# Kernel optimization log

Measured on AMD Instinct MI355X. Metric: run time of the kernel, lower is better.

## Reference

```python
"""Hybrid bidirectional encoder layer.

Each layer: macaron half-step SwiGLU FFN -> parallel token-mixing sub-layer
(differential attention branch + bidirectional multi-scale retention branch,
both fed by one combined input projection, each projected to D_MODEL, merged by
per-channel sigmoid gates computed from the normalised input, then one output
projection) -> macaron half-step SwiGLU FFN. Every sub-layer is pre-RMSNorm and
adaLN-modulated (shift, scale, residual gate) by the per-sequence vector c.

Inputs:  x (BATCH, SEQ, D_MODEL) f32, c (BATCH, D_MODEL) f32,
         positions (BATCH, SEQ) int32, per-layer parameters stacked on a
         leading DEPTH axis.
Output:  (BATCH, SEQ, D_MODEL)
"""
import math
import jax
import jax.numpy as jnp
from jax import lax
import numpy as np

D_MODEL = 1024
BATCH = 8
SEQ = 2048
DEPTH = 1

DA_HEADS = 4
DA_HEAD_DIM = 64
DA_V_DIM = 2 * DA_HEAD_DIM
RET_HEADS = 4
RET_QK_DIM = 64
RET_V_DIM = 128
RET_CHUNK = 128
Q_BLOCK = 128
D_FF = 2816
ROPE_THETA = 10000.0
EPS = 1e-6
N_MOD = 9

DA_QK_W = DA_HEADS * 2 * DA_HEAD_DIM
DA_V_W = DA_HEADS * DA_V_DIM
RET_QK_W = RET_HEADS * RET_QK_DIM
RET_V_W = RET_HEADS * RET_V_DIM
IN_SPLITS = (DA_QK_W, DA_QK_W, DA_V_W, RET_QK_W, RET_QK_W, RET_V_W, RET_V_W, D_MODEL, D_MODEL)
IN_WIDTH = 2 * DA_QK_W + DA_V_W + 2 * RET_QK_W + 2 * RET_V_W + 2 * D_MODEL


def rmsnorm(x, g):
    xf = x.astype(jnp.float32)
    y = xf * lax.rsqrt(jnp.mean(xf * xf, axis=-1, keepdims=True) + EPS)
    return (y * g.astype(jnp.float32)).astype(x.dtype)


def rope_half(x, pos):
    d = x.shape[-1]
    inv = 1.0 / (ROPE_THETA ** (jnp.arange(0, d, 2, dtype=jnp.float32) / d))
    ang = pos.astype(jnp.float32)[..., None] * inv
    cos = jnp.cos(ang)[:, :, None, :]
    sin = jnp.sin(ang)[:, :, None, :]
    xf = x.astype(jnp.float32)
    x1, x2 = xf[..., : d // 2], xf[..., d // 2:]
    return jnp.concatenate([x1 * cos - x2 * sin, x2 * cos + x1 * sin], axis=-1).astype(x.dtype)


def retnet_rotate(x, pos):
    d = x.shape[-1]
    angle = 1.0 / (ROPE_THETA ** jnp.linspace(0.0, 1.0, d // 2, dtype=jnp.float32))
    ang = pos.astype(jnp.float32)[..., None] * angle
    cos = jnp.cos(ang)[:, :, None, :]
    sin = jnp.sin(ang)[:, :, None, :]
    xf = x.astype(jnp.float32)
    xe, xo = xf[..., 0::2], xf[..., 1::2]
    out = jnp.stack([xe * cos - xo * sin, xo * cos + xe * sin], axis=-1)
    return out.reshape(x.shape).astype(x.dtype)


def swiglu(h, w1, w3, w2):
    return (jax.nn.silu(h @ w1) * (h @ w3)) @ w2


def diff_attention(q, k, v, lam):
    b, nh, _, s, d = q.shape
    nq = s // Q_BLOCK
    scale = d ** -0.5
    qb = q.reshape(b, nh, 2, nq, Q_BLOCK, d).transpose(3, 0, 1, 2, 4, 5)

    def block(qblk):
        sc = jnp.einsum('bhmqd,bhmkd->bhmqk', qblk, k).astype(jnp.float32) * scale
        p = jax.nn.softmax(sc, axis=-1)
        w = p[:, :, 0] - lam * p[:, :, 1]
        return jnp.einsum('bhqk,bhkv->bhqv', w.astype(v.dtype), v)

    o = lax.map(block, qb)
    return o.transpose(1, 0, 3, 2, 4).reshape(b, s, nh, v.shape[-1])


def retention_chunkwise(q, k, v, log_gamma):
    b, nh, s, dk = q.shape
    dv = v.shape[-1]
    n = s // RET_CHUNK
    qc = q.reshape(b, nh, n, RET_CHUNK, dk)
    kc = k.reshape(b, nh, n, RET_CHUNK, dk)
    vc = v.reshape(b, nh, n, RET_CHUNK, dv)
    idx = jnp.arange(RET_CHUNK, dtype=jnp.float32)
    rel = idx[:, None] - idx[None, :]
    lower = rel >= 0
    lg = log_gamma[:, None, None]
    dmat = jnp.where(lower[None], jnp.exp(jnp.where(lower, rel, 0.0)[None] * lg), 0.0)
    scores = jnp.einsum('bhncd,bhnjd->bhncj', qc, kc) * dmat[None, :, None]
    intra = jnp.einsum('bhncj,bhnje->bhnce', scores, vc)
    zeta = jnp.exp((RET_CHUNK - 1.0 - idx)[None, :] * log_gamma[:, None])
    xi = jnp.exp((idx + 1.0)[None, :] * log_gamma[:, None])
    kv = jnp.einsum('bhnjd,bhnje->nbhde', kc * zeta[None, :, None, :, None], vc)
    chunk_decay = jnp.exp(RET_CHUNK * log_gamma)[None, :, None, None]

    def step(state, kv_n):
        return state * chunk_decay + kv_n, state

    _, r_prev = lax.scan(step, jnp.zeros((b, nh, dk, dv), jnp.float32), kv)
    cross = jnp.einsum('bhncd,nbhde->bhnce', qc * xi[None, :, None, :, None], r_prev)
    return (intra + cross).reshape(b, nh, s, dv)


def token_mixing(h, positions, w_in, b_merge, da_q_gain, da_k_gain, lq1, lk1, lq2, lk2,
                 da_subln, ret_decay_f, ret_decay_b, ret_norm, w_branch_a, w_branch_r,
                 w_out, lam_init):
    b, s, _ = h.shape
    z = h @ w_in
    split_idx = [int(i) for i in np.cumsum(IN_SPLITS)[:-1]]
    qa, ka, va, qr, kr, vr, ret_gate, merge_a, merge_r = jnp.split(z, split_idx, axis=-1)

    qa = rope_half(rmsnorm(qa.reshape(b, s, DA_HEADS * 2, DA_HEAD_DIM), da_q_gain), positions)
    ka = rope_half(rmsnorm(ka.reshape(b, s, DA_HEADS * 2, DA_HEAD_DIM), da_k_gain), positions)
    qa = qa.reshape(b, s, DA_HEADS, 2, DA_HEAD_DIM).transpose(0, 2, 3, 1, 4)
    ka = ka.reshape(b, s, DA_HEADS, 2, DA_HEAD_DIM).transpose(0, 2, 3, 1, 4)
    va = va.reshape(b, s, DA_HEADS, DA_V_DIM).transpose(0, 2, 1, 3)
    f32 = jnp.float32
    lam = (jnp.exp(jnp.sum(lq1.astype(f32) * lk1.astype(f32)))
           - jnp.exp(jnp.sum(lq2.astype(f32) * lk2.astype(f32))) + lam_init)
    oa = diff_attention(qa, ka, va, lam)
    oa = (rmsnorm(oa, da_subln) * (1.0 - lam_init)).reshape(b, s, DA_V_W)

    qr = retnet_rotate(qr.reshape(b, s, RET_HEADS, RET_QK_DIM), positions)
    kr = retnet_rotate(kr.reshape(b, s, RET_HEADS, RET_QK_DIM), positions) * (RET_QK_DIM ** -0.5)
    qr = qr.astype(f32).transpose(0, 2, 1, 3)
    kr = kr.astype(f32).transpose(0, 2, 1, 3)
    vr = vr.reshape(b, s, RET_HEADS, RET_V_DIM).astype(f32).transpose(0, 2, 1, 3)
    lg_f = jax.nn.log_sigmoid(ret_decay_f.astype(f32))
    lg_b = jax.nn.log_sigmoid(ret_decay_b.astype(f32))
    y_f = retention_chunkwise(qr, kr, vr, lg_f)
    y_b = jnp.flip(retention_chunkwise(jnp.flip(qr, 2), jnp.flip(kr, 2), jnp.flip(vr, 2), lg_b), 2)
    y = (y_f + y_b).transpose(0, 2, 1, 3).astype(h.dtype)
    y = rmsnorm(y, ret_norm).reshape(b, s, RET_V_W) * jax.nn.silu(ret_gate)

    p_a = oa @ w_branch_a
    p_r = y @ w_branch_r
    merged = (jax.nn.sigmoid(merge_a + b_merge[0]) * p_a
              + jax.nn.sigmoid(merge_r + b_merge[1]) * p_r)
    return merged @ w_out


def setup_inputs(seed: int = 0) -> dict:
    key = jax.random.key(seed)
    ks = jax.random.split(key, 32)
    f32 = jnp.float32
    L = DEPTH
    D = D_MODEL

    def nrm(k, shape, scale):
        return jax.random.normal(k, shape, f32) * scale

    def gain(k, shape):
        return 1.0 + 0.05 * jax.random.normal(k, shape, f32)

    base_logit = jnp.log(2.0 ** (5.0 + jnp.arange(RET_HEADS, dtype=f32)) - 1.0)
    offset = jax.random.randint(ks[2], (BATCH, 1), 0, 1024, dtype=jnp.int32)
    positions = jnp.arange(SEQ, dtype=jnp.int32)[None, :] + offset
    return {
        'x': nrm(ks[0], (BATCH, SEQ, D), 1.0),
        'c': nrm(ks[1], (BATCH, D), 1.0),
        'positions': positions,
        'w_ada': nrm(ks[3], (L, D, N_MOD * D), D ** -0.5),
        'b_ada': nrm(ks[4], (L, N_MOD * D), 0.02),
        'norm_ffn1': gain(ks[5], (L, D)),
        'ffn1_w1': nrm(ks[6], (L, D, D_FF), D ** -0.5),
        'ffn1_w3': nrm(ks[7], (L, D, D_FF), D ** -0.5),
        'ffn1_w2': nrm(ks[8], (L, D_FF, D), D_FF ** -0.5),
        'norm_mix': gain(ks[9], (L, D)),
        'w_in': nrm(ks[10], (L, D, IN_WIDTH), D ** -0.5),
        'b_merge': nrm(ks[11], (L, 2, D), 0.02),
        'da_q_gain': gain(ks[12], (L, DA_HEAD_DIM)),
        'da_k_gain': gain(ks[13], (L, DA_HEAD_DIM)),
        'da_lambda_q1': nrm(ks[14], (L, DA_HEAD_DIM), 0.1),
        'da_lambda_k1': nrm(ks[15], (L, DA_HEAD_DIM), 0.1),
        'da_lambda_q2': nrm(ks[16], (L, DA_HEAD_DIM), 0.1),
        'da_lambda_k2': nrm(ks[17], (L, DA_HEAD_DIM), 0.1),
        'da_subln': gain(ks[18], (L, DA_V_DIM)),
        'ret_decay_f': base_logit[None] + nrm(ks[19], (L, RET_HEADS), 0.1),
        'ret_decay_b': base_logit[None] + nrm(ks[20], (L, RET_HEADS), 0.1),
        'ret_norm': gain(ks[21], (L, RET_V_DIM)),
        'w_branch_a': nrm(ks[22], (L, DA_V_W, D), DA_V_W ** -0.5),
        'w_branch_r': nrm(ks[23], (L, RET_V_W, D), RET_V_W ** -0.5),
        'w_out': nrm(ks[24], (L, D, D), D ** -0.5),
        'norm_ffn2': gain(ks[25], (L, D)),
        'ffn2_w1': nrm(ks[26], (L, D, D_FF), D ** -0.5),
        'ffn2_w3': nrm(ks[27], (L, D, D_FF), D ** -0.5),
        'ffn2_w2': nrm(ks[28], (L, D_FF, D), D_FF ** -0.5),
    }


def reference(x, c, positions, w_ada, b_ada, norm_ffn1, ffn1_w1, ffn1_w3, ffn1_w2,
              norm_mix, w_in, b_merge, da_q_gain, da_k_gain, da_lambda_q1, da_lambda_k1,
              da_lambda_q2, da_lambda_k2, da_subln, ret_decay_f, ret_decay_b, ret_norm,
              w_branch_a, w_branch_r, w_out, norm_ffn2, ffn2_w1, ffn2_w3, ffn2_w2):
    b = x.shape[0]
    for l in range(DEPTH):
        lam_init = 0.8 - 0.6 * math.exp(-0.3 * l)
        mod = (jax.nn.silu(c) @ w_ada[l] + b_ada[l]).reshape(b, N_MOD, 1, D_MODEL)
        sh1, sc1, g1, sh2, sc2, g2, sh3, sc3, g3 = [mod[:, i] for i in range(N_MOD)]

        h = rmsnorm(x, norm_ffn1[l]) * (1.0 + sc1) + sh1
        x = x + 0.5 * g1 * swiglu(h, ffn1_w1[l], ffn1_w3[l], ffn1_w2[l])

        h = rmsnorm(x, norm_mix[l]) * (1.0 + sc2) + sh2
        x = x + g2 * token_mixing(h, positions, w_in[l], b_merge[l], da_q_gain[l], da_k_gain[l],
                                  da_lambda_q1[l], da_lambda_k1[l], da_lambda_q2[l], da_lambda_k2[l],
                                  da_subln[l], ret_decay_f[l], ret_decay_b[l], ret_norm[l],
                                  w_branch_a[l], w_branch_r[l], w_out[l], lam_init)

        h = rmsnorm(x, norm_ffn2[l]) * (1.0 + sc3) + sh3
        x = x + 0.5 * g3 * swiglu(h, ffn2_w1[l], ffn2_w3[l], ffn2_w2[l])
    return x
```

## Files before the change

### kernel.hip

```cpp
#include <hip/hip_runtime.h>
#include <hip/hip_cooperative_groups.h>
#include <cstdio>
#include <cstdint>
#include <cmath>
namespace cg = cooperative_groups;

namespace pg8 {
#define PG8_LAS __attribute__((address_space(3)))
typedef unsigned short bf16_t;
typedef short bf16x8 __attribute__((ext_vector_type(8)));
typedef float f32x4 __attribute__((ext_vector_type(4)));
typedef unsigned u32x4 __attribute__((ext_vector_type(4)));
constexpr int BM = 256, BK = 64, HALF = 128, HTB = HALF * BK * 2  , STAGE_BYTES = 8 * HTB, NXCD = 8, WGM = 8;

__host__ __device__ __forceinline__ int lds_byte(int r, int c) { const int st = (r >> 4) * 2 + (c >> 5), rr = r & 15, cc = c & 31, ob = rr * 64 + cc * 2; return st * 1024 + (ob ^ (((ob >> 9) & 1) << 5)); }
__host__ __device__ __forceinline__ void stage_rc(int b, int& R, int& C) { const int st = b / 1024, sb = b % 1024, swz = sb ^ (((sb >> 9) & 1) << 5); R = (st >> 1) * 16 + swz / 64; C = (st & 1) * 32 + (swz % 64) / 2; }
__host__ __device__ __forceinline__ int perm32(int rho) { const int n = rho >> 4, i = rho & 15; return 8 * (i >> 2) + 4 * n + (i & 3); }

struct Unit { int pm, pn; };
struct Gemm { const bf16_t* A; const bf16_t* Bt; int M, N, K; };

struct StaticOrder {
    int nM, nN, nwg, G, c;
    __host__ __device__ void init(int M, int N, int G_, int c_) { nM = M / BM; nN = N / BM; nwg = nM * nN; G = G_; c = c_; }
    __host__ __device__ bool next(int i, Unit& u) const {
        const long L = (long)i * G + c; if (L >= nwg) return false;
        int wgid = (int)L; { const int q = nwg / NXCD, r = nwg % NXCD, xcd = wgid % NXCD, off = wgid / NXCD; wgid = (xcd < r ? xcd * (q + 1) : r * (q + 1) + (xcd - r) * q) + off; }
        const int nig = WGM * nN, gid = wgid / nig, fm = gid * WGM, gsz = (nM - fm) < WGM ? (nM - fm) : WGM;
        u.pm = fm + ((wgid % nig) % gsz); u.pn = (wgid % nig) / gsz; return true;
    }
    __device__ __forceinline__ void a_ready(const Unit&) const {}
    __device__ __forceinline__ void done(const Unit&) const {}
};

__device__ __forceinline__ unsigned cvt_pk_bf16(float lo, float hi) { unsigned r; asm volatile("v_cvt_pk_bf16_f32 %0, %1, %2" : "=v"(r) : "v"(lo), "v"(hi)); return r; }
typedef float f32x2 __attribute__((ext_vector_type(2)));
__device__ __forceinline__ float bflo(unsigned w) { return __uint_as_float(w << 16); }
__device__ __forceinline__ float bfhi(unsigned w) { return __uint_as_float(w & 0xffff0000u); }
__device__ __forceinline__ float sigm(float v) { return __builtin_amdgcn_rcpf(1.f + __builtin_amdgcn_exp2f(-1.4426950408889634f * v)); }
__device__ __forceinline__ float silu(float v) { return v * sigm(v); }
__device__ __forceinline__ u32x4 pack8(const float (&o)[8]) { u32x4 w; w.x = cvt_pk_bf16(o[0], o[1]); w.y = cvt_pk_bf16(o[2], o[3]); w.z = cvt_pk_bf16(o[4], o[5]); w.w = cvt_pk_bf16(o[6], o[7]); return w; }

struct EpiUp {
    static constexpr bool PERM = true, AFTER_DRAIN = false;
    bf16_t* U; int ldu;
    __device__ __forceinline__ void operator()(const f32x4 (&acc)[2][2][4][2], const Unit& u, int wr, int wc, int fr, int fq) const {
        const int row0 = u.pm * BM + wr * 64 + fr, col0 = u.pn * 128 + wc * 32 + 8 * fq;
#pragma unroll
        for (int ai = 0; ai < 2; ++ai)
#pragma unroll
            for (int m = 0; m < 4; ++m) {
                float o[8];
#pragma unroll
                for (int n = 0; n < 2; ++n)
#pragma unroll
                    for (int e = 0; e < 4; ++e) o[4 * n + e] = silu(acc[ai][0][m][n][e]) * acc[ai][1][m][n][e];
                *(u32x4*)(U + (size_t)(row0 + ai * HALF + m * 16) * ldu + col0) = pack8(o);
            }
    }
};
struct EpiRes {
    static constexpr bool PERM = false, AFTER_DRAIN = false;
    const float* xin; float* xout; const float* gate; float scale;
    __device__ __forceinline__ void operator()(const f32x4 (&acc)[2][2][4][2], const Unit& u, int wr, int wc, int fr, int fq) const {
        const int b = u.pm >> 3, col0 = u.pn * BM + wc * 32 + 4 * fq;
        f32x4 gv[2][2];
#pragma unroll
        for (int bj = 0; bj < 2; ++bj)
#pragma unroll
            for (int n = 0; n < 2; ++n) gv[bj][n] = *(const f32x4*)(gate + (size_t)b * 9216 + col0 + bj * HALF + n * 16) * scale;
#pragma unroll
        for (int ai = 0; ai < 2; ++ai)
#pragma unroll
            for (int m = 0; m < 4; ++m) { const size_t off = (size_t)(u.pm * BM + ai * HALF + wr * 64 + m * 16 + fr) * 1024 + col0;
#pragma unroll
                for (int bj = 0; bj < 2; ++bj)
#pragma unroll
                    for (int n = 0; n < 2; ++n) { const f32x4 xi = *(const f32x4*)(xin + off + bj * HALF + n * 16); *(f32x4*)(xout + off + bj * HALF + n * 16) = xi + gv[bj][n] * acc[ai][bj][m][n]; } }
    }
};
struct EpiIn {
    static constexpr bool PERM = true, AFTER_DRAIN = false;
    bf16_t *QA, *KA, *VA, *QR, *KR, *VR, *RG, *GA, *GR; const float *gq, *gk, *bmerge, *cosA, *sinA, *cosR, *sinR; float qscale;
    __device__ __forceinline__ void operator()(const f32x4 (&acc)[2][2][4][2], const Unit& u, int wr, int wc, int fr, int fq) const {
        const int pn = u.pn, row0 = u.pm * BM + wr * 64 + fr, d0 = 8 * fq;
        if (pn < 4) {
            const bool isq = pn < 2; bf16_t* dst = isq ? QA : KA; const float* g = isq ? gq : gk; const float osc = isq ? qscale : 1.f;
            const int hh = 4 * (pn & 1) + wc;
            float g0[8], g1[8];
#pragma unroll
            for (int e = 0; e < 8; ++e) { g0[e] = g[d0 + e]; g1[e] = g[32 + d0 + e]; }
#pragma unroll
            for (int ai = 0; ai < 2; ++ai)
#pragma unroll
                for (int m = 0; m < 4; ++m) { const int row = row0 + ai * HALF + m * 16;
                    float x0[8], x1[8], ss = 0.f;
#pragma unroll
                    for (int n = 0; n < 2; ++n)
#pragma unroll
                        for (int e = 0; e < 4; ++e) { x0[4 * n + e] = acc[ai][0][m][n][e]; x1[4 * n + e] = acc[ai][1][m][n][e]; }
#pragma unroll
                    for (int e = 0; e < 8; ++e) ss += x0[e] * x0[e] + x1[e] * x1[e];
                    ss += __shfl_xor(ss, 16); ss += __shfl_xor(ss, 32);
                    const float rstd = __builtin_amdgcn_rsqf(ss * (1.f / 64.f) + 1e-6f);
                    const f32x4 c0 = *(const f32x4*)(cosA + (size_t)row * 32 + d0), c1 = *(const f32x4*)(cosA + (size_t)row * 32 + d0 + 4);
                    const f32x4 s0 = *(const f32x4*)(sinA + (size_t)row * 32 + d0), s1 = *(const f32x4*)(sinA + (size_t)row * 32 + d0 + 4);
                    float o0[8], o1[8];
#pragma unroll
                    for (int e = 0; e < 8; ++e) { const float c = e < 4 ? c0[e & 3] : c1[e & 3], s = e < 4 ? s0[e & 3] : s1[e & 3];
                        const float a = x0[e] * rstd * g0[e], bb = x1[e] * rstd * g1[e]; o0[e] = (a * c - bb * s) * osc; o1[e] = (bb * c + a * s) * osc; }
                    bf16_t* p = dst + (size_t)row * 512 + 64 * hh + d0;
                    *(u32x4*)p = pack8(o0); *(u32x4*)(p + 32) = pack8(o1); }
        } else if (pn == 6 || pn == 7) {
            bf16_t* dst = pn == 6 ? QR : KR; const float osc = pn == 6 ? 1.f : 0.125f;
#pragma unroll
            for (int ai = 0; ai < 2; ++ai)
#pragma unroll
                for (int m = 0; m < 4; ++m) { const int row = row0 + ai * HALF + m * 16;
                    const f32x4 c0 = *(const f32x4*)(cosR + (size_t)row * 32 + d0), c1 = *(const f32x4*)(cosR + (size_t)row * 32 + d0 + 4);
                    const f32x4 s0 = *(const f32x4*)(sinR + (size_t)row * 32 + d0), s1 = *(const f32x4*)(sinR + (size_t)row * 32 + d0 + 4);
                    float o0[8], o1[8];
#pragma unroll
                    for (int n = 0; n < 2; ++n)
#pragma unroll
                        for (int e = 0; e < 4; ++e) { const float c = n == 0 ? c0[e] : c1[e], s = n == 0 ? s0[e] : s1[e]; const float xe = acc[ai][0][m][n][e], xo = acc[ai][1][m][n][e];
                            o0[4 * n + e] = (xe * c - xo * s) * osc; o1[4 * n + e] = (xo * c + xe * s) * osc; }
                    bf16_t* p = dst + (size_t)row * 256 + 64 * wc + d0;
                    *(u32x4*)p = pack8(o0); *(u32x4*)(p + 32) = pack8(o1); }
        } else {
            bf16_t* dst; int ld, cb, op; const float* bias = nullptr;
            if (pn < 6) { dst = VA; ld = 512; cb = 256 * (pn - 4); op = 0; }
            else if (pn < 10) { dst = VR; ld = 512; cb = 256 * (pn - 8); op = 0; }
            else if (pn < 12) { dst = RG; ld = 512; cb = 256 * (pn - 10); op = 1; }
            else if (pn < 16) { dst = GA; ld = 1024; cb = 256 * (pn - 12); op = 2; bias = bmerge; }
            else { dst = GR; ld = 1024; cb = 256 * (pn - 16); op = 2; bias = bmerge + 1024; }
#pragma unroll
            for (int bj = 0; bj < 2; ++bj) { const int col = cb + bj * HALF + wc * 32 + d0;
                f32x4 b0 = (f32x4){0.f, 0.f, 0.f, 0.f}, b1 = b0; if (op == 2) { b0 = *(const f32x4*)(bias + col); b1 = *(const f32x4*)(bias + col + 4); }
#pragma unroll
                for (int ai = 0; ai < 2; ++ai)
#pragma unroll
                    for (int m = 0; m < 4; ++m) { const int row = row0 + ai * HALF + m * 16; float o[8];
#pragma unroll
                        for (int e = 0; e < 4; ++e) { float v0 = acc[ai][bj][m][0][e] + b0[e], v1 = acc[ai][bj][m][1][e] + b1[e];
                            if (op == 1) { v0 = silu(v0); v1 = silu(v1); } else if (op == 2) { v0 = sigm(v0); v1 = sigm(v1); }
                            o[e] = v0; o[4 + e] = v1; }
                        *(u32x4*)(dst + (size_t)row * ld + col) = pack8(o); } }
        }
    }
};
template <int MODE> struct EpiBr {
    static constexpr bool PERM = true, AFTER_DRAIN = false;
    bf16_t* T; const bf16_t* G;
    __device__ __forceinline__ void operator()(const f32x4 (&acc)[2][2][4][2], const Unit& u, int wr, int wc, int fr, int fq) const {
        const int row0 = u.pm * BM + wr * 64 + fr, col0 = u.pn * BM + wc * 32 + 8 * fq;
#pragma unroll
        for (int ai = 0; ai < 2; ++ai)
#pragma unroll
            for (int m = 0; m < 4; ++m)
#pragma unroll
                for (int bj = 0; bj < 2; ++bj) { const size_t off = (size_t)(row0 + ai * HALF + m * 16) * 1024 + col0 + bj * HALF;
                    const u32x4 gw = *(const u32x4*)(G + off); u32x4 tw = (u32x4){0u, 0u, 0u, 0u}; if (MODE == 1) tw = *(const u32x4*)(T + off);
                    const f32x4 a0 = acc[ai][bj][m][0], a1 = acc[ai][bj][m][1]; float o[8];
                    o[0] = bflo(gw.x) * a0[0]; o[1] = bfhi(gw.x) * a0[1]; o[2] = bflo(gw.y) * a0[2]; o[3] = bfhi(gw.y) * a0[3];
                    o[4] = bflo(gw.z) * a1[0]; o[5] = bfhi(gw.z) * a1[1]; o[6] = bflo(gw.w) * a1[2]; o[7] = bfhi(gw.w) * a1[3];
                    if (MODE == 1) { o[0] += bflo(tw.x); o[1] += bfhi(tw.x); o[2] += bflo(tw.y); o[3] += bfhi(tw.y); o[4] += bflo(tw.z); o[5] += bfhi(tw.z); o[6] += bflo(tw.w); o[7] += bfhi(tw.w); }
                    *(u32x4*)(T + off) = pack8(o); }
    }
};
template <class Epi, class Sched, bool ALIGN_EPI = false, bool SP2 = false>
__device__ __forceinline__ void gemm_phase(PG8_LAS unsigned char* lds, const Gemm g, const Sched& S, const Epi& E) {
    const int tid = threadIdx.x, wid = __builtin_amdgcn_readfirstlane(tid >> 6), lane = tid & 63, wr = wid >> 2, wc = wid & 3, fr = lane & 15, fq = lane >> 4;
    const int K = g.K, nt = K / BK;
    unsigned voffA[2], voffB[2];
#pragma unroll
    for (int i = 0; i < 2; ++i) { int R, C; stage_rc(tid * 16 + i * 8192, R, C); const int Rb = Epi::PERM ? ((R & ~31) + perm32(R & 31)) : R;
        voffA[i] = (unsigned)(R * K + C) * 2u; voffB[i] = (unsigned)(Rb * K + C) * 2u; }
    const size_t kstep = (size_t)(BK * 2);
    const size_t hstep = (size_t)HALF * K * 2;
    const size_t tstep = 2 * hstep;
    const unsigned ldsw = (unsigned)wid * 1024u;
    const int aoff = lds_byte(wr * 64 + fr, fq * 8), boff = lds_byte(wc * 32 + fr, fq * 8);
#define PG8_SA(b, h) (((b) * 2 + (h)) * HTB)
#define PG8_SB(b, h) ((4 + (b) * 2 + (h)) * HTB)
#define PG8_STAGE(bufoff, gbase, voff) do { _Pragma("unroll") for (int _i = 0; _i < 2; ++_i) \
        __builtin_amdgcn_global_load_lds((const unsigned*)((const char*)(gbase) + (voff)[_i]), (PG8_LAS unsigned*)(lds + (bufoff) + ldsw + _i * 8192), 16, 0, 0); } while (0)
#define PG8_LDA(dst, b, h) do { _Pragma("unroll") for (int m = 0; m < 4; ++m) _Pragma("unroll") for (int k = 0; k < 2; ++k) dst[m][k] = *(const PG8_LAS bf16x8*)(lds + PG8_SA(b, h) + aoff + m * 2048 + k * 1024); } while (0)
#define PG8_LDB(dst, b, h) do { _Pragma("unroll") for (int n = 0; n < 2; ++n) _Pragma("unroll") for (int k = 0; k < 2; ++k) dst[n][k] = *(const PG8_LAS bf16x8*)(lds + PG8_SB(b, h) + boff + n * 2048 + k * 1024); } while (0)
// ... 257 lines not shown
    __syncthreads();
    if (mp == 0) {
        float ssq[16];
#pragma unroll
        for (int r = 0; r < 16; ++r) ssq[r] = 0.f;
#pragma unroll
        for (int c = 0; c < 4; ++c)
#pragma unroll
            for (int r = 0; r < 16; ++r) { const float v = o[c][r] * rl[r] - X[crow(r, hi) * 128 + 32 * c + r32]; o[c][r] = v; ssq[r] += v * v; }
#pragma unroll
        for (int r = 0; r < 16; ++r) {
#pragma unroll
            for (int x = 1; x < 32; x <<= 1) ssq[r] += __shfl_xor(ssq[r], x);
            ssq[r] = __builtin_amdgcn_rsqf(ssq[r] * (1.f / 128.f) + 1e-6f) * 0.8f; }
#pragma unroll
        for (int c = 0; c < 4; ++c) { const float sg = subln[32 * c + r32];
#pragma unroll
            for (int r = 0; r < 16; ++r) OA[(tokb + q0 + crow(r, hi)) * 512 + h * 128 + 32 * c + r32] = f2bf(o[c][r] * ssq[r] * sg); }
    }
    __syncthreads();
}

__device__ __forceinline__ void ret_state_task(LAS uchar* wl, int task, const bf16* KR, const bf16* VR, bf16* RT, const float* dec_f, const float* dec_b, int lane) {
    const int dt = task & 3, et = (task >> 2) & 7, dir = (task >> 5) & 1, h = (task >> 6) & 3, b = task >> 8;
    const float x = dir ? dec_b[h] : dec_f[h];
    const float lg2 = -log1pf(expf(-x)) * LOG2E, decay = ex2(128.f * lg2);
    f32x4 st = (f32x4){0.f, 0.f, 0.f, 0.f};
    const int g = lane >> 4, li = lane & 15, q = li >> 2, p = li & 3, hc = lane & 1;
    for (int step = 0; step < 16; ++step) {
        const int n = dir ? 15 - step : step;
        bf16* rt = RT + ((((size_t)(b * 4 + h) * 2 + dir) * 16 + n) * 128 + 16 * et) * 64 + 16 * dt;
#pragma unroll
        for (int r = 0; r < 4; ++r) rt[(4 * g + r) * 64 + li] = f2bf(st[r]);
        if (step == 15) break;
        const size_t tok0 = (size_t)b * SEQ + n * 128;
#pragma unroll
        for (int i = 0; i < 4; ++i) { const int row = 32 * i + (lane >> 1);
            const u32x4 vv = *(const u32x4*)(VR + (tok0 + row) * 512 + 128 * h + 16 * et + 8 * hc);
            const u32x4 kk = *(const u32x4*)(KR + (tok0 + row) * 256 + 64 * h + 16 * dt + 8 * hc);
            const float z = dir ? ex2((float)row * lg2) : ex2((float)(127 - row) * lg2);
            u32x4 ks; ks.x = cvtpk(pg8::bflo(kk.x) * z, pg8::bfhi(kk.x) * z); ks.y = cvtpk(pg8::bflo(kk.y) * z, pg8::bfhi(kk.y) * z); ks.z = cvtpk(pg8::bflo(kk.z) * z, pg8::bfhi(kk.z) * z); ks.w = cvtpk(pg8::bflo(kk.w) * z, pg8::bfhi(kk.w) * z);
            *(LAS u32x4*)(wl + row * 32 + 16 * hc) = vv; *(LAS u32x4*)(wl + 4096 + row * 32 + 16 * hc) = ks; }
        f32x4 acc = (f32x4){0.f, 0.f, 0.f, 0.f};
#pragma unroll
        for (int s = 0; s < 4; ++s) { const int ra = 32 * s + 8 * g + q;
            const s16x4 a0 = vtr(wl + ra * 32 + 8 * p), a1 = vtr(wl + (ra + 4) * 32 + 8 * p), b0 = vtr(wl + 4096 + ra * 32 + 8 * p), b1 = vtr(wl + 4096 + (ra + 4) * 32 + 8 * p);
            const bf16x8 A = (bf16x8){a0[0], a0[1], a0[2], a0[3], a1[0], a1[1], a1[2], a1[3]}, B = (bf16x8){b0[0], b0[1], b0[2], b0[3], b1[0], b1[1], b1[2], b1[3]};
            acc = __builtin_amdgcn_mfma_f32_16x16x32_bf16(A, B, acc, 0, 0, 0); }
        st = st * decay + acc;
        LDS_WAIT(); asm volatile("" ::: "memory");
    }
}

__device__ __forceinline__ void ret_unit(LAS uchar* lds, int b, int h, int n, const bf16* QR, const bf16* KR, bf16* VRY, const bf16* RT, const bf16* RG, const float* ret_norm, float lgf2, float lgb2) {
    int tid = threadIdx.x; asm volatile("" : "+v"(tid));
    const int lane = tid & 63, wid = __builtin_amdgcn_readfirstlane(tid >> 6), ib = wid & 3, eh = wid >> 2, r32 = lane & 31, hi = lane >> 5;
    const size_t tok0 = (size_t)b * SEQ + n * 128;
    { u32x4 tk[2], tv[4];
#pragma unroll
      for (int i = 0; i < 2; ++i) { const int pc = tid + 512 * i, row = pc >> 3, ch = pc & 7; tk[i] = *(const u32x4*)(KR + (tok0 + row) * 256 + 64 * h + 8 * ch); }
#pragma unroll
      for (int i = 0; i < 4; ++i) { const int pc = tid + 512 * i, row = pc >> 4, ch = pc & 15; tv[i] = *(const u32x4*)(VRY + (tok0 + row) * 512 + 128 * h + 8 * ch); }
#pragma unroll
      for (int i = 0; i < 2; ++i) { const int pc = tid + 512 * i, row = pc >> 3, ch = pc & 7; *(LAS u32x4*)(lds + koff(row, ch)) = tk[i]; }
#pragma unroll
      for (int i = 0; i < 4; ++i) { const int pc = tid + 512 * i, row = pc >> 4, ch = pc & 15; *(LAS u32x4*)(lds + 16384 + voff(row, ch)) = tv[i]; } }
    bf16x8 qf[4];
    { const bf16* qp = QR + (tok0 + 32 * ib + r32) * 256 + 64 * h + 8 * hi;
#pragma unroll
      for (int s = 0; s < 4; ++s) qf[s] = *(const bf16x8*)(qp + 16 * s); }
    __syncthreads();
    f32x16 y[2];
#pragma unroll
    for (int cc = 0; cc < 2; ++cc) {
        const bf16* rF = RT + ((((size_t)(b * 4 + h) * 2 + 0) * 16 + n) * 128 + 64 * eh + 32 * cc + r32) * 64 + 8 * hi;
        const bf16* rB = rF + (size_t)16 * 128 * 64;
        f32x16 af, ab;
#pragma unroll
        for (int r = 0; r < 16; ++r) { af[r] = 0.f; ab[r] = 0.f; }
#pragma unroll
        for (int s = 0; s < 4; ++s) { const bf16x8 bf_ = *(const bf16x8*)(rF + 16 * s), bb_ = *(const bf16x8*)(rB + 16 * s); af = MFMA32(qf[s], bf_, af); ab = MFMA32(qf[s], bb_, ab); }
#pragma unroll
        for (int r = 0; r < 16; ++r) { const int i = 32 * ib + crow(r, hi); y[cc][r] = ex2((float)(i + 1) * lgf2) * af[r] + ex2((float)(128 - i) * lgb2) * ab[r]; }
    }
    LAS const uchar* vb = lds + 16384;
#pragma unroll
    for (int jb = 0; jb < 4; ++jb) {
        f32x16 st;
#pragma unroll
        for (int r = 0; r < 16; ++r) st[r] = 0.f;
#pragma unroll
        for (int s = 0; s < 4; ++s) { const bf16x8 kf = *(LAS const bf16x8*)(lds + koff(32 * jb + r32, 2 * s + hi)); st = MFMA32(kf, qf[s], st); }
#pragma unroll
        for (int r = 0; r < 16; ++r) { const int df = (32 * ib + r32) - (32 * jb + crow(r, hi));
            const float fac = df > 0 ? ex2((float)df * lgf2) : (df < 0 ? ex2((float)(-df) * lgb2) : 2.0f); st[r] *= fac; }
        const bf16x8 pw0 = pack8f(st, 0), pw1 = pack8f(st, 8);
#pragma unroll
        for (int cc = 0; cc < 2; ++cc) { y[cc] = MFMA32(pw0, vfrag(vb, 2 * jb, 2 * eh + cc, lane), y[cc]); y[cc] = MFMA32(pw1, vfrag(vb, 2 * jb + 1, 2 * eh + cc, lane), y[cc]); }
    }
    float ssq[16];
#pragma unroll
    for (int r = 0; r < 16; ++r) { float v = y[0][r] * y[0][r] + y[1][r] * y[1][r];
#pragma unroll
        for (int x = 1; x < 32; x <<= 1) v += __shfl_xor(v, x);
        ssq[r] = v; }
    LAS float* sbuf = (LAS float*)(lds + 49152);
    if (r32 == 0) {
#pragma unroll
        for (int r = 0; r < 16; ++r) sbuf[wid * 32 + crow(r, hi)] = ssq[r]; }
    __syncthreads();
#pragma unroll
    for (int r = 0; r < 16; ++r) ssq[r] = __builtin_amdgcn_rsqf((ssq[r] + sbuf[(wid ^ 4) * 32 + crow(r, hi)]) * (1.f / 128.f) + 1e-6f);
#pragma unroll
    for (int cc = 0; cc < 2; ++cc) { const int e = 64 * eh + 32 * cc + r32; const float gn = ret_norm[e];
#pragma unroll
        for (int r = 0; r < 16; ++r) { const size_t off = (tok0 + 32 * ib + crow(r, hi)) * 512 + 128 * h + e; VRY[off] = f2bf(y[cc][r] * ssq[r] * gn * bf2f(RG[off])); } }
    __syncthreads();
}
#ifndef MK_N_LAUNCHES
#define MK_N_LAUNCHES 1
#endif
constexpr int N_PHASES = 12;
__global__ void __launch_bounds__(NWAVES * 64, 2) mk_fwd(Args args) {
    extern __shared__ __attribute__((aligned(16))) unsigned char lds_raw[];
    LAS uchar* lds = (LAS uchar*)lds_raw;
    cg::grid_group grid = cg::this_grid();
    const int tid = threadIdx.x, lane = tid & 63, wave = __builtin_amdgcn_readfirstlane(tid >> 6);
    const int G = gridDim.x, bx = blockIdx.x, vcu = (G % 8 == 0) ? (bx % 8) * (G / 8) + bx / 8 : bx;
    const int gw = vcu * NWAVES + wave, NGW = G * NWAVES;
    uchar* ws = args.ws;
#define x (args.in[0])
#define cvec (args.in[1])
#define positions ((const int*)args.in[2])
#define w_ada (args.in[3])
#define b_ada (args.in[4])
#define out (args.out)
#define mod ((float*)(ws + WS_MOD))
#define W13A ((bf16*)(ws + WS_W13A))
#define W2A ((bf16*)(ws + WS_W2A))
#define WIN ((bf16*)(ws + WS_WIN))
#define WA ((bf16*)(ws + WS_WA))
#define WR ((bf16*)(ws + WS_WR))
#define WO ((bf16*)(ws + WS_WO))
#define W13B ((bf16*)(ws + WS_W13B))
#define W2B ((bf16*)(ws + WS_W2B))
#define cosA ((float*)(ws + WS_TAB))
#define sinA ((float*)(ws + WS_TAB + 2 * MiB))
#define cosR ((float*)(ws + WS_TAB + 4 * MiB))
#define sinR ((float*)(ws + WS_TAB + 6 * MiB))
#define H ((bf16*)(ws + WS_H))
#define RT ((bf16*)(ws + WS_H))
#define U ((bf16*)(ws + WS_Z))
#define QA ((bf16*)(ws + WS_QA))
#define KA ((bf16*)(ws + WS_KA))
#define VA ((bf16*)(ws + WS_VA))
#define QR ((bf16*)(ws + WS_QR))
#define KR ((bf16*)(ws + WS_KR))
#define VR ((bf16*)(ws + WS_VR))
#define RG ((bf16*)(ws + WS_RG))
#define GA ((bf16*)(ws + WS_GA))
#define GR ((bf16*)(ws + WS_GR))
#define T ((bf16*)(ws + WS_T))
    const int lo = args.ph_lo, hi_ph = args.ph_hi;
#ifndef PHMASK
#define PHMASK 0xffff
#endif
#define IN(k) (((PHMASK >> (k)) & 1) && lo <= (k) && (k) < hi_ph)
#define SEAM(k) do { if (IN(k) && IN((k) + 1)) grid.sync(); } while (0)

    if (IN(0)) {
        LAS float* scr = (LAS float*)(lds + wave * 16384);
        constexpr int I13 = 16 * 176, I2 = 44 * 32, IIN = 16 * 160, IBR = 8 * 32, IO = 16 * 32;
        constexpr int NITEMS = 2 * I13 + 2 * I2 + IIN + 2 * IBR + IO;
        for (int it = gw; it < NITEMS; it += NGW) {
            int r = it;
            if (r < I13) { tr_w13(args.in[6], args.in[7], W13A, r, scr, lane); continue; } r -= I13;
            if (r < I2) { tr_plain(args.in[8], FF, D, W2A, r, scr, lane); continue; } r -= I2;
            if (r < IIN) { tr_win(args.in[10], WIN, r, scr, lane); continue; } r -= IIN;
            if (r < IBR) { tr_plain(args.in[22], 512, D, WA, r, scr, lane); continue; } r -= IBR;
            if (r < IBR) { tr_plain(args.in[23], 512, D, WR, r, scr, lane); continue; } r -= IBR;
            if (r < IO) { tr_plain(args.in[24], D, D, WO, r, scr, lane); continue; } r -= IO;
            if (r < I13) { tr_w13(args.in[26], args.in[27], W13B, r, scr, lane); continue; } r -= I13;
            tr_plain(args.in[28], FF, D, W2B, r, scr, lane);
        }
        for (int task = gw; task < 144 * 16; task += NGW) {
            const int cgp = task % 144, ks = task / 144, n = 64 * cgp + lane;
            float sv[8], a[8];
#pragma unroll
            for (int b = 0; b < 8; ++b) { sv[b] = pg8::silu(cvec[b * D + 64 * ks + lane]); a[b] = 0.f; }
#pragma unroll 8
            for (int kk = 0; kk < 64; ++kk) { const float w = w_ada[(size_t)(64 * ks + kk) * NMOD + n];
#pragma unroll
                for (int b = 0; b < 8; ++b) a[b] += __uint_as_float(__builtin_amdgcn_readlane(__float_as_uint(sv[b]), kk)) * w; }
            const float bias = ks == 0 ? b_ada[n] : 0.f;
#pragma unroll
            for (int b = 0; b < 8; ++b) atomicAdd(mod + (size_t)b * NMOD + n, a[b] + bias);
        }
        for (int idx = (vcu * NWAVES * 64 + tid); idx < M * 32; idx += G * NWAVES * 64) {
            const int tok = idx >> 5, i = idx & 31; const double pos = (double)positions[tok];
            const double TWO_PI_HI = 6.283185307179586, TWO_PI_LO = 2.4492935982947064e-16, INV2PI = 0.15915494309189535;
            { const double inv = exp2(-13.287712379549449 * (double)i / 32.0); const double a = pos * inv, k = rint(a * INV2PI); double r = fma(-k, TWO_PI_HI, a); r = fma(-k, TWO_PI_LO, r); const float rf = (float)r; cosA[idx] = cosf(rf); sinA[idx] = sinf(rf); }
            { const double inv = exp2(-13.287712379549449 * (double)i / 31.0); const double a = pos * inv, k = rint(a * INV2PI); double r = fma(-k, TWO_PI_HI, a); r = fma(-k, TWO_PI_LO, r); const float rf = (float)r; cosR[idx] = cosf(rf); sinR[idx] = sinf(rf); }
        }
    }
    SEAM(0);
    if (IN(1)) norm_phase(x, args.in[5], mod + 0 * D, mod + 1 * D, H, gw, NGW, lane);
    SEAM(1);
    if (IN(2)) { pg8::Gemm g{H, W13A, M, 2 * FF, D}; pg8::StaticOrder S; S.init(M, 2 * FF, G, bx); pg8::EpiUp E{U, FF};
        pg8::gemm_phase<pg8::EpiUp, pg8::StaticOrder, true, true>(lds, g, S, E); }
    SEAM(2);
    if (IN(3)) { pg8::Gemm g{U, W2A, M, D, FF}; pg8::StaticOrder S; S.init(M, D, G, bx); pg8::EpiRes E{x, out, mod + 2 * D, 0.5f};
        pg8::gemm_phase<pg8::EpiRes, pg8::StaticOrder, true, true>(lds, g, S, E); }
    SEAM(3);
    if (IN(4)) norm_phase(out, args.in[9], mod + 3 * D, mod + 4 * D, H, gw, NGW, lane);
    SEAM(4);
    if (IN(5)) { pg8::Gemm g{H, WIN, M, NIN, D}; pg8::StaticOrder S; S.init(M, NIN, G, bx);
        pg8::EpiIn E{QA, KA, VA, QR, KR, VR, RG, GA, GR, args.in[12], args.in[13], args.in[11], cosA, sinA, cosR, sinR, QSCALE};
        pg8::gemm_phase<pg8::EpiIn, pg8::StaticOrder, true, true>(lds, g, S, E); }
    SEAM(5);
    if (IN(6)) { for (int task = gw; task < 2048; task += NGW) ret_state_task(lds + wave * 8192, task, KR, VR, RT, args.in[19], args.in[20], lane); }
    SEAM(6);
    if (IN(7)) {
        const float l1 = wave_sum(args.in[14][lane] * args.in[15][lane]), l2 = wave_sum(args.in[16][lane] * args.in[17][lane]);
        const float lam = expf(l1) - expf(l2) + 0.2f;
        float mq = fabsf(args.in[12][lane]), mk = fabsf(args.in[13][lane]);
#pragma unroll
        for (int o = 1; o < 64; o <<= 1) { mq = fmaxf(mq, __shfl_xor(mq, o)); mk = fmaxf(mk, __shfl_xor(mk, o)); }
        const float negC = -(8.0f * LOG2E * mq * mk);
#ifndef NO_ATT
        for (int u = vcu; u < 512; u += G) attn_unit(lds, u >> 6, (u >> 4) & 3, u & 15, QA, KA, VA, QA, negC, lam, args.in[18]);
#endif
#ifndef NO_RET
        for (int u = vcu; u < 512; u += G) { const int b = u >> 6, h = (u >> 4) & 3;
            const float lgf2 = -log1pf(expf(-args.in[19][h])) * LOG2E, lgb2 = -log1pf(expf(-args.in[20][h])) * LOG2E;
            ret_unit(lds, b, h, u & 15, QR, KR, VR, RT, RG, args.in[21], lgf2, lgb2); }
#endif
    }
    SEAM(7);
    if (IN(8)) {
        { pg8::Gemm g{QA, WA, M, D, 512}; pg8::StaticOrder S; S.init(M, D, G, bx); pg8::EpiBr<0> E{T, GA}; pg8::gemm_phase<pg8::EpiBr<0>, pg8::StaticOrder, true, true>(lds, g, S, E); }
        { pg8::Gemm g{VR, WR, M, D, 512}; pg8::StaticOrder S; S.init(M, D, G, bx); pg8::EpiBr<1> E{T, GR}; pg8::gemm_phase<pg8::EpiBr<1>, pg8::StaticOrder, true, true>(lds, g, S, E); }
    }
    SEAM(8);
    if (IN(9)) { pg8::Gemm g{T, WO, M, D, D}; pg8::StaticOrder S; S.init(M, D, G, bx); pg8::EpiRes E{out, out, mod + 5 * D, 1.0f};
        pg8::gemm_phase<pg8::EpiRes, pg8::StaticOrder, true, true>(lds, g, S, E); }
    SEAM(9);
    if (IN(10)) norm_phase(out, args.in[25], mod + 6 * D, mod + 7 * D, H, gw, NGW, lane);
    SEAM(10);
    if (IN(11)) { pg8::Gemm g{H, W13B, M, 2 * FF, D}; pg8::StaticOrder S; S.init(M, 2 * FF, G, bx); pg8::EpiUp E{U, FF};
        pg8::gemm_phase<pg8::EpiUp, pg8::StaticOrder, true, true>(lds, g, S, E); }
    SEAM(11);
    if (IN(12)) { pg8::Gemm g{U, W2B, M, D, FF}; pg8::StaticOrder S; S.init(M, D, G, bx); pg8::EpiRes E{out, out, mod + 8 * D, 0.5f};
        pg8::gemm_phase<pg8::EpiRes, pg8::StaticOrder, true, true>(lds, g, S, E); }
#undef IN
#undef SEAM
}

#undef x
#undef cvec
#undef positions
#undef w_ada
#undef b_ada
#undef out
#undef mod
#undef W13A
#undef W2A
#undef WIN
#undef WA
#undef WR
#undef WO
#undef W13B
#undef W2B
#undef cosA
#undef sinA
#undef cosR
#undef sinR
#undef H
#undef RT
#undef U
#undef QA
#undef KA
#undef VA
#undef QR
#undef KR
#undef VR
#undef RG
#undef GA
#undef GR
#undef T
extern "C" void kernel_launch(void* const* d_in, const int* in_sizes, int n_in, void* d_out, int out_size, void* d_ws, size_t ws_size, hipStream_t stream) {
    static int grid = 0;
    if (grid == 0) {
        if (n_in != 29 || out_size != M * D || ws_size < WS_END) { fprintf(stderr, "kernel_launch: unexpected shapes (n_in %d out %d ws %zu)\n", n_in, out_size, ws_size); grid = -1; return; }
        int dev = 0, cus = 0, per_cu = 0;
        (void)hipGetDevice(&dev); (void)hipDeviceGetAttribute(&cus, hipDeviceAttributeMultiprocessorCount, dev);
        if (hipFuncSetAttribute((const void*)mk_fwd, hipFuncAttributeMaxDynamicSharedMemorySize, LDS_BYTES) != hipSuccess) { fprintf(stderr, "kernel_launch: hipFuncSetAttribute failed\n"); grid = -1; return; }
        if (hipOccupancyMaxActiveBlocksPerMultiprocessor(&per_cu, (const void*)mk_fwd, NWAVES * 64, LDS_BYTES) != hipSuccess || per_cu < 1) { fprintf(stderr, "kernel_launch: occupancy query says %d\n", per_cu); per_cu = 1; }
        (void)hipGetLastError();
        grid = cus * 1;
        if (grid <= 0) grid = 256;
    }
    if (grid < 0) return;
    (void)hipMemsetAsync((char*)d_ws + WS_CTL, 0, CTL_ZERO_BYTES, stream);
    Args a{};
    for (int i = 0; i < 29; ++i) a.in[i] = (const float*)d_in[i];
    a.out = (float*)d_out; a.ws = (unsigned char*)d_ws;
#if MK_N_LAUNCHES == 1
    a.ph_lo = 0; a.ph_hi = N_PHASES + 1;
    void* kargs[] = {&a};
    hipError_t e = hipLaunchCooperativeKernel((const void*)mk_fwd, dim3(grid), dim3(NWAVES * 64), kargs, LDS_BYTES, stream);
    if (e != hipSuccess) fprintf(stderr, "kernel_launch: cooperative launch failed: %s (grid %d)\n", hipGetErrorString(e), grid);
#else
    for (int p = 0; p <= N_PHASES; ++p) { a.ph_lo = p; a.ph_hi = p + 1; hipLaunchKernelGGL(mk_fwd, dim3(grid), dim3(NWAVES * 64), LDS_BYTES, stream, a); }
#endif
}
```

Before: 1.437 ms.

## Replace grid.sync with hierarchical per-XCD barrier and add phase-duplication probes

Adds a two-level barrier that first counts arrivals within each XCD and then across XCDs, using relaxed agent-scope atomics, sleep-based spinning and a timeout. Every phase seam after the first now uses it in place of cooperative grid.sync, to cut grid-wide synchronisation cost. The change also writes attention output to a separate OA buffer instead of overwriting QA in place, has EpiIn derive its pointers from workspace offsets, and adds DUPMASK/RETDUP/XSYNC macros that repeat phases for timing. The new barrier depends on XCC_ID hardware register reads and has a timeout fallback that could break correctness if it fires.

```diff
diff --git a/kernel.hip b/kernel.hip
--- a/kernel.hip
+++ b/kernel.hip
@@ -4,6 +4,7 @@
 #include <cstdint>
 #include <cmath>
 namespace cg = cooperative_groups;
+
 
 namespace pg8 {
 #define PG8_LAS __attribute__((address_space(3)))
@@ -81,11 +82,13 @@
 };
 struct EpiIn {
     static constexpr bool PERM = true, AFTER_DRAIN = false;
-    bf16_t *QA, *KA, *VA, *QR, *KR, *VR, *RG, *GA, *GR; const float *gq, *gk, *bmerge, *cosA, *sinA, *cosR, *sinR; float qscale;
+    unsigned char* ws; const float *gq, *gk, *bmerge; float qscale;
+    static constexpr size_t Mi = 1u << 20, oTAB = 50 * Mi, oZ = 90 * Mi;
+    static constexpr size_t oQA = oZ, oKA = oZ + 16 * Mi, oVA = oZ + 32 * Mi, oQR = oZ + 48 * Mi, oKR = oZ + 56 * Mi, oVR = oZ + 64 * Mi, oRG = oZ + 80 * Mi, oGA = oZ + 96 * Mi, oGR = oZ + 128 * Mi;
     __device__ __forceinline__ void operator()(const f32x4 (&acc)[2][2][4][2], const Unit& u, int wr, int wc, int fr, int fq) const {
         const int pn = u.pn, row0 = u.pm * BM + wr * 64 + fr, d0 = 8 * fq;
         if (pn < 4) {
-            const bool isq = pn < 2; bf16_t* dst = isq ? QA : KA; const float* g = isq ? gq : gk; const float osc = isq ? qscale : 1.f;
+            const bool isq = pn < 2; bf16_t* dst = (bf16_t*)(ws + (isq ? oQA : oKA)); const float* cosA = (const float*)(ws + oTAB); const float* sinA = (const float*)(ws + oTAB + 2 * Mi); const float* g = isq ? gq : gk; const float osc = isq ? qscale : 1.f;
             const int hh = 4 * (pn & 1) + wc;
             float g0[8], g1[8];
 #pragma unroll
@@ -112,7 +115,7 @@
                     bf16_t* p = dst + (size_t)row * 512 + 64 * hh + d0;
                     *(u32x4*)p = pack8(o0); *(u32x4*)(p + 32) = pack8(o1); }
         } else if (pn == 6 || pn == 7) {
-            bf16_t* dst = pn == 6 ? QR : KR; const float osc = pn == 6 ? 1.f : 0.125f;
+            bf16_t* dst = (bf16_t*)(ws + (pn == 6 ? oQR : oKR)); const float* cosR = (const float*)(ws + oTAB + 4 * Mi); const float* sinR = (const float*)(ws + oTAB + 6 * Mi); const float osc = pn == 6 ? 1.f : 0.125f;
 #pragma unroll
             for (int ai = 0; ai < 2; ++ai)
 #pragma unroll
@@ -129,11 +132,11 @@
                     *(u32x4*)p = pack8(o0); *(u32x4*)(p + 32) = pack8(o1); }
         } else {
             bf16_t* dst; int ld, cb, op; const float* bias = nullptr;
-            if (pn < 6) { dst = VA; ld = 512; cb = 256 * (pn - 4); op = 0; }
-            else if (pn < 10) { dst = VR; ld = 512; cb = 256 * (pn - 8); op = 0; }
-            else if (pn < 12) { dst = RG; ld = 512; cb = 256 * (pn - 10); op = 1; }
-            else if (pn < 16) { dst = GA; ld = 1024; cb = 256 * (pn - 12); op = 2; bias = bmerge; }
-            else { dst = GR; ld = 1024; cb = 256 * (pn - 16); op = 2; bias = bmerge + 1024; }
+            if (pn < 6) { dst = (bf16_t*)(ws + oVA); ld = 512; cb = 256 * (pn - 4); op = 0; }
+            else if (pn < 10) { dst = (bf16_t*)(ws + oVR); ld = 512; cb = 256 * (pn - 8); op = 0; }
+            else if (pn < 12) { dst = (bf16_t*)(ws + oRG); ld = 512; cb = 256 * (pn - 10); op = 1; }
+            else if (pn < 16) { dst = (bf16_t*)(ws + oGA); ld = 1024; cb = 256 * (pn - 12); op = 2; bias = bmerge; }
+            else { dst = (bf16_t*)(ws + oGR); ld = 1024; cb = 256 * (pn - 16); op = 2; bias = bmerge + 1024; }
 #pragma unroll
             for (int bj = 0; bj < 2; ++bj) { const int col = cb + bj * HALF + wc * 32 + d0;
                 f32x4 b0 = (f32x4){0.f, 0.f, 0.f, 0.f}, b1 = b0; if (op == 2) { b0 = *(const f32x4*)(bias + col); b1 = *(const f32x4*)(bias + col + 4); }
@@ -497,7 +500,7 @@
     }
 }
 
-__device__ __forceinline__ void ret_unit(LAS uchar* lds, int b, int h, int n, const bf16* QR, const bf16* KR, bf16* VRY, const bf16* RT, const bf16* RG, const float* ret_norm, float lgf2, float lgb2) {
+__device__ __forceinline__ void ret_unit(LAS uchar* lds, int b, int h, int n, const bf16* QR, const bf16* KR, bf16* VRY, const bf16* RT, const bf16* RG, const float* ret_norm, float lgf2, float lgb2, bool nostore) {
     int tid = threadIdx.x; asm volatile("" : "+v"(tid));
     const int lane = tid & 63, wid = __builtin_amdgcn_readfirstlane(tid >> 6), ib = wid & 3, eh = wid >> 2, r32 = lane & 31, hi = lane >> 5;
     const size_t tok0 = (size_t)b * SEQ + n * 128;
@@ -559,9 +562,78 @@
 #pragma unroll
     for (int cc = 0; cc < 2; ++cc) { const int e = 64 * eh + 32 * cc + r32; const float gn = ret_norm[e];
 #pragma unroll
-        for (int r = 0; r < 16; ++r) { const size_t off = (tok0 + 32 * ib + crow(r, hi)) * 512 + 128 * h + e; VRY[off] = f2bf(y[cc][r] * ssq[r] * gn * bf2f(RG[off])); } }
+        for (int r = 0; r < 16; ++r) { const size_t off = (tok0 + 32 * ib + crow(r, hi)) * 512 + 128 * h + e; const unsigned short ov = f2bf(y[cc][r] * ssq[r] * gn * bf2f(RG[off])); if (!nostore) VRY[off] = ov; } }
     __syncthreads();
 }
+#define RLX_AGENT __ATOMIC_RELAXED, __HIP_MEMORY_SCOPE_AGENT
+#define XB_TMO      128
+#define XB_XCNT(j)  (256  + 64 * (j))
+#define XB_XSUB(j)  (1280 + 64 * (j))
+#define XB_XGEN(j)  (2304 + 64 * (j))
+#define XB_TOP      3328
+#define XB_TOPGEN   3392
+#define XCD_BAR_WORDS 3456
+#define XB_SPIN_CAP (1u << 18)
+
+__device__ __forceinline__ unsigned xb_ld(unsigned* p)              { return __hip_atomic_load(p, __ATOMIC_RELAXED, __HIP_MEMORY_SCOPE_AGENT); }
+__device__ __forceinline__ unsigned xb_add(unsigned* p, unsigned v) { return __hip_atomic_fetch_add(p, v, __ATOMIC_RELAXED, __HIP_MEMORY_SCOPE_AGENT); }
+__device__ __forceinline__ unsigned xb_xcc_id() { return (unsigned)__builtin_amdgcn_s_getreg((3 << 11) | 20) & 0xFu; }
+#define XB_SPIN(cond, bar) do { unsigned _sp = 0; while (cond) { __builtin_amdgcn_s_sleep(1); \
+    if ((++_sp & 255u) == 0u) { if (xb_ld(&(bar)[XB_TMO])) break; if (_sp > XB_SPIN_CAP) { atomicAdd(&(bar)[XB_TMO], 1u); break; } } } } while (0)
+
+struct XcdBarrier {
+    unsigned* bar; unsigned x;
+    volatile LAS unsigned* st;
+};
+
+__device__ __forceinline__ XcdBarrier xcd_barrier_post(unsigned* bar, volatile LAS unsigned* st) {
+    XcdBarrier b; b.bar = bar; b.x = xb_xcc_id(); b.st = st;
+    if (threadIdx.x == 0) (void)xb_add(&bar[XB_XCNT(b.x)], 1u);
+    return b;
+}
+__device__ __forceinline__ void xcd_barrier_complete(unsigned* bar, unsigned x, unsigned& nloc, unsigned& nx) {
+    const unsigned G = gridDim.x * gridDim.y * gridDim.z;
+    unsigned sum, cnt, mine, sp = 0u;
+    for (;;) {
+        sum = 0u; cnt = 0u; mine = 0u;
+#pragma unroll
+        for (unsigned j = 0; j < 16; ++j) { const unsigned c = xb_ld(&bar[XB_XCNT(j)]); sum += c; cnt += (c > 0u) ? 1u : 0u; mine = (j == x) ? c : mine; }
+        if (sum == G) break;
+        __builtin_amdgcn_s_sleep(1);
+        if ((++sp & 255u) == 0u) { if (xb_ld(&bar[XB_TMO])) break; if (sp > XB_SPIN_CAP) { atomicAdd(&bar[XB_TMO], 1u); break; } }
+    }
+    nloc = mine > 0u ? mine : 1u; nx = cnt > 0u ? cnt : 1u;
+}
+
+__device__ __forceinline__ void xcd_barrier(const XcdBarrier& b) {
+    asm volatile("s_waitcnt vmcnt(0)" ::: "memory");
+    __syncthreads();
+    if (threadIdx.x == 0) {
+        unsigned* bar = b.bar;
+        __builtin_amdgcn_s_waitcnt(0);
+        unsigned nloc = b.st[0], nx = b.st[1];
+        if (nloc == 0u) { xcd_barrier_complete(bar, b.x, nloc, nx); b.st[0] = nloc; b.st[1] = nx; }
+        const unsigned old = xb_add(&bar[XB_XSUB(b.x)], 1u);
+        const unsigned gen = old / nloc;
+        if (old + 1u == (gen + 1u) * nloc) {
+            __builtin_amdgcn_fence(__ATOMIC_RELEASE, "agent");
+            asm volatile("s_waitcnt vmcnt(0)" ::: "memory");
+            const unsigned og = xb_add(&bar[XB_TOP], 1u);
+            const unsigned tg = og / nx;
+            if (og + 1u == (tg + 1u) * nx) xb_add(&bar[XB_TOPGEN], 1u);
+            else XB_SPIN(xb_ld(&bar[XB_TOPGEN]) == tg, bar);
+            __builtin_amdgcn_fence(__ATOMIC_ACQUIRE, "agent");
+            xb_add(&bar[XB_XGEN(b.x)], 1u);
+            asm volatile("s_waitcnt vmcnt(0)" ::: "memory");
+        } else {
+            XB_SPIN(xb_ld(&bar[XB_XGEN(b.x)]) == gen, bar);
+            __builtin_amdgcn_fence(__ATOMIC_ACQUIRE, "agent");
+            asm volatile("s_waitcnt vmcnt(0)" ::: "memory");
+        }
+    }
+    __syncthreads();
+}
+
 #ifndef MK_N_LAUNCHES
 #define MK_N_LAUNCHES 1
 #endif
@@ -574,6 +646,10 @@
     const int G = gridDim.x, bx = blockIdx.x, vcu = (G % 8 == 0) ? (bx % 8) * (G / 8) + bx / 8 : bx;
     const int gw = vcu * NWAVES + wave, NGW = G * NWAVES;
     uchar* ws = args.ws;
+    volatile LAS unsigned* MISC = (volatile LAS unsigned*)(lds + RING_BYTES + 320);
+    if (tid < 64) ((LAS unsigned*)(lds + RING_BYTES))[tid * 2] = 0u, ((LAS unsigned*)(lds + RING_BYTES))[tid * 2 + 1] = 0u;
+    __syncthreads();
+    XcdBarrier bar = xcd_barrier_post((unsigned*)(ws + WS_CTL + 512 * 1024), MISC + 8);
 #define x (args.in[0])
 #define cvec (args.in[1])
 #define positions ((const int*)args.in[2])
@@ -606,14 +682,19 @@
 #define GA ((bf16*)(ws + WS_GA))
 #define GR ((bf16*)(ws + WS_GR))
 #define T ((bf16*)(ws + WS_T))
+#define OA ((bf16*)(ws + WS_H + 16 * MiB))
     const int lo = args.ph_lo, hi_ph = args.ph_hi;
 #ifndef PHMASK
 #define PHMASK 0xffff
 #endif
 #define IN(k) (((PHMASK >> (k)) & 1) && lo <= (k) && (k) < hi_ph)
-#define SEAM(k) do { if (IN(k) && IN((k) + 1)) grid.sync(); } while (0)
-
-    if (IN(0)) {
+#ifndef DUPMASK
+#define DUPMASK 0
+#endif
+#define REPS(k) _Pragma("unroll") for (int rep_ = 0; rep_ < (((DUPMASK >> (k)) & 1) ? 2 : 1); ++rep_)
+#define SEAM(k) do { if (IN(k) && IN((k) + 1)) { if ((k) == 0) grid.sync(); else xcd_barrier(bar); } } while (0)
+
+    if (IN(0)) REPS(0) {
         LAS float* scr = (LAS float*)(lds + wave * 16384);
         constexpr int I13 = 16 * 176, I2 = 44 * 32, IIN = 16 * 160, IBR = 8 * 32, IO = 16 * 32;
         constexpr int NITEMS = 2 * I13 + 2 * I2 + IIN + 2 * IBR + IO;
@@ -628,7 +709,7 @@
             if (r < I13) { tr_w13(args.in[26], args.in[27], W13B, r, scr, lane); continue; } r -= I13;
             tr_plain(args.in[28], FF, D, W2B, r, scr, lane);
         }
-        for (int task = gw; task < 144 * 16; task += NGW) {
+        if (rep_ == 0) for (int task = gw; task < 144 * 16; task += NGW) {
             const int cgp = task % 144, ks = task / 144, n = 64 * cgp + lane;
             float sv[8], a[8];
 #pragma unroll
@@ -649,21 +730,25 @@
         }
     }
     SEAM(0);
-    if (IN(1)) norm_phase(x, args.in[5], mod + 0 * D, mod + 1 * D, H, gw, NGW, lane);
+#ifdef XSYNC
+    for (int i_ = 0; i_ < XSYNC; ++i_) xcd_barrier(bar);
+#endif
+    if (IN(1)) REPS(1) norm_phase(x, args.in[5], mod + 0 * D, mod + 1 * D, H, gw, NGW, lane);
     SEAM(1);
-    if (IN(2)) { pg8::Gemm g{H, W13A, M, 2 * FF, D}; pg8::StaticOrder S; S.init(M, 2 * FF, G, bx); pg8::EpiUp E{U, FF};
+    if (IN(2)) REPS(2) { pg8::Gemm g{H, W13A, M, 2 * FF, D}; pg8::StaticOrder S; S.init(M, 2 * FF, G, bx); pg8::EpiUp E{U, FF};
         pg8::gemm_phase<pg8::EpiUp, pg8::StaticOrder, true, true>(lds, g, S, E); }
     SEAM(2);
-    if (IN(3)) { pg8::Gemm g{U, W2A, M, D, FF}; pg8::StaticOrder S; S.init(M, D, G, bx); pg8::EpiRes E{x, out, mod + 2 * D, 0.5f};
+    if (IN(3)) REPS(3) { pg8::Gemm g{U, W2A, M, D, FF}; pg8::StaticOrder S; S.init(M, D, G, bx); pg8::EpiRes E{x, out, mod + 2 * D, 0.5f};
         pg8::gemm_phase<pg8::EpiRes, pg8::StaticOrder, true, true>(lds, g, S, E); }
     SEAM(3);
     if (IN(4)) norm_phase(out, args.in[9], mod + 3 * D, mod + 4 * D, H, gw, NGW, lane);
     SEAM(4);
-    if (IN(5)) { pg8::Gemm g{H, WIN, M, NIN, D}; pg8::StaticOrder S; S.init(M, NIN, G, bx);
-        pg8::EpiIn E{QA, KA, VA, QR, KR, VR, RG, GA, GR, args.in[12], args.in[13], args.in[11], cosA, sinA, cosR, sinR, QSCALE};
+    if (IN(5)) REPS(5) { pg8::Gemm g{H, WIN, M, NIN, D}; pg8::StaticOrder S; S.init(M, NIN, G, bx);
+        pg8::EpiIn E{ws, args.in[12], args.in[13], args.in[11], QSCALE};
+        static_assert(pg8::EpiIn::oTAB == WS_TAB && pg8::EpiIn::oZ == WS_Z && pg8::EpiIn::oGR == WS_GR && pg8::EpiIn::oVR == WS_VR, "EpiIn workspace map");
         pg8::gemm_phase<pg8::EpiIn, pg8::StaticOrder, true, true>(lds, g, S, E); }
     SEAM(5);
-    if (IN(6)) { for (int task = gw; task < 2048; task += NGW) ret_state_task(lds + wave * 8192, task, KR, VR, RT, args.in[19], args.in[20], lane); }
+    if (IN(6)) REPS(6) { for (int task = gw; task < 2048; task += NGW) ret_state_task(lds + wave * 8192, task, KR, VR, RT, args.in[19], args.in[20], lane); }
     SEAM(6);
     if (IN(7)) {
         const float l1 = wave_sum(args.in[14][lane] * args.in[15][lane]), l2 = wave_sum(args.in[16][lane] * args.in[17][lane]);
@@ -673,17 +758,20 @@
         for (int o = 1; o < 64; o <<= 1) { mq = fmaxf(mq, __shfl_xor(mq, o)); mk = fmaxf(mk, __shfl_xor(mk, o)); }
         const float negC = -(8.0f * LOG2E * mq * mk);
 #ifndef NO_ATT
-        for (int u = vcu; u < 512; u += G) attn_unit(lds, u >> 6, (u >> 4) & 3, u & 15, QA, KA, VA, QA, negC, lam, args.in[18]);
+        _Pragma("unroll 1") for (int rep_ = 0; rep_ < (((DUPMASK >> 7) & 1) ? 2 : 1); ++rep_) for (int u = vcu; u < 512; u += G) attn_unit(lds, u >> 6, (u >> 4) & 3, u & 15, QA, KA, VA, OA, negC, lam, args.in[18]);
 #endif
 #ifndef NO_RET
         for (int u = vcu; u < 512; u += G) { const int b = u >> 6, h = (u >> 4) & 3;
             const float lgf2 = -log1pf(expf(-args.in[19][h])) * LOG2E, lgb2 = -log1pf(expf(-args.in[20][h])) * LOG2E;
-            ret_unit(lds, b, h, u & 15, QR, KR, VR, RT, RG, args.in[21], lgf2, lgb2); }
+#ifdef RETDUP
+            ret_unit(lds, b, h, u & 15, QR, KR, VR, RT, RG, args.in[21], lgf2, lgb2, args.ph_lo != 12345);
+#endif
+            ret_unit(lds, b, h, u & 15, QR, KR, VR, RT, RG, args.in[21], lgf2, lgb2, false); }
 #endif
     }
     SEAM(7);
     if (IN(8)) {
-        { pg8::Gemm g{QA, WA, M, D, 512}; pg8::StaticOrder S; S.init(M, D, G, bx); pg8::EpiBr<0> E{T, GA}; pg8::gemm_phase<pg8::EpiBr<0>, pg8::StaticOrder, true, true>(lds, g, S, E); }
+        { pg8::Gemm g{OA, WA, M, D, 512}; pg8::StaticOrder S; S.init(M, D, G, bx); pg8::EpiBr<0> E{T, GA}; pg8::gemm_phase<pg8::EpiBr<0>, pg8::StaticOrder, true, true>(lds, g, S, E); }
         { pg8::Gemm g{VR, WR, M, D, 512}; pg8::StaticOrder S; S.init(M, D, G, bx); pg8::EpiBr<1> E{T, GR}; pg8::gemm_phase<pg8::EpiBr<1>, pg8::StaticOrder, true, true>(lds, g, S, E); }
     }
     SEAM(8);
@@ -733,6 +821,7 @@
 #undef GA
 #undef GR
 #undef T
+#undef OA
 extern "C" void kernel_launch(void* const* d_in, const int* in_sizes, int n_in, void* d_out, int out_size, void* d_ws, size_t ws_size, hipStream_t stream) {
     static int grid = 0;
     if (grid == 0) {
```

Measured after the change: 1.154 ms. 1.25x faster.
